# Performance work log

Hardware: AMD Instinct MI355X
Metric: run time of the kernel (lower is better)

The kernel has to match this reference:

```python
"""One inference step of a conditioned hybrid decoder trunk (DEPTH layers) for a prompt group and a sample group sharing one set of weights.

Per layer: adaLN(c) -> RMSNorm -> single combined input projection whose columns feed
  branch A (Conformer convolution module: GLU -> causal depthwise conv width 31 -> LayerNorm -> swish -> pointwise),
  branch B (chunked causal gMLP spatial gating, 8 head groups, chunks of 128 positions),
  and two per-channel sigmoid branch gates; gated merge -> output projection -> adaLN-gated residual;
  then adaLN(c) -> RMSNorm -> PEER product-key expert retrieval (16384 single-neuron experts) -> adaLN-gated residual.
Final RMSNorm.

Inputs:
  x_prompt   (BATCH, SEQ, D_MODEL)            positions 0..SEQ-1
  x_sample   (DEC_BATCH, DEC_SEQ, D_MODEL)    positions PAST_LEN..PAST_LEN+DEC_SEQ-1
  state_conv (DEPTH, DEC_BATCH, CONV_W-1, D_CONV)  last 30 GLU output rows of each running sequence
  c_prompt   (BATCH, D_MODEL), c_sample (DEC_BATCH, D_MODEL)  conditioning vectors
  weights with a leading DEPTH axis, g_final (D_MODEL,)
Returns (y_prompt, y_sample, conv_state_prompt, conv_state_sample, gmlp_v_sample):
  y_prompt          (BATCH, SEQ, D_MODEL)
  y_sample          (DEC_BATCH, DEC_SEQ, D_MODEL)
  conv_state_prompt (DEPTH, BATCH, CONV_W-1, D_CONV)
  conv_state_sample (DEPTH, DEC_BATCH, CONV_W-1, D_CONV)
  gmlp_v_sample     (DEPTH, DEC_BATCH, DEC_SEQ, D_GMLP)  normalised v rows opening the new 128-position chunk
"""
import jax, jax.numpy as jnp
from jax import lax

D_MODEL = 1024
BATCH = 8
SEQ = 2048
DEPTH = 1
DEC_BATCH = 128
DEC_SEQ = 1

D_CONV = D_MODEL // 2
CONV_W = 31
D_GMLP = D_MODEL // 2
GMLP_HEADS = 8
GMLP_HEAD_DIM = D_GMLP // GMLP_HEADS
CHUNK = 128
IN_W = 2 * D_CONV + 2 * D_GMLP + 2 * D_MODEL
PEER_HEADS = 8
N_KEYS = 128
N_EXPERTS = N_KEYS * N_KEYS
D_KEY = 256
TOPK = 16
PEER_BLOCK = 128
EPS = 1e-6


def rmsnorm(x, g):
    xf = x.astype(jnp.float32)
    y = xf * lax.rsqrt(jnp.mean(xf * xf, axis=-1, keepdims=True) + EPS)
    return (y * g.astype(jnp.float32)).astype(x.dtype)


def layernorm(x, g, b):
    xf = x.astype(jnp.float32)
    mu = jnp.mean(xf, axis=-1, keepdims=True)
    var = jnp.mean(jnp.square(xf - mu), axis=-1, keepdims=True)
    y = (xf - mu) * lax.rsqrt(var + EPS)
    return (y * g.astype(jnp.float32) + b.astype(jnp.float32)).astype(x.dtype)


def causal_dwconv(full, w, b):
    y = lax.conv_general_dilated(full, w[:, None, :], window_strides=(1,), padding="VALID",
                                 dimension_numbers=("NWC", "WIO", "NWC"),
                                 feature_group_count=full.shape[-1])
    return y + b


def chunk_spatial_gate(v, w_s, b_s):
    n, s, _ = v.shape
    L = min(CHUNK, s)
    vh = v.reshape(n, s // L, L, GMLP_HEADS, GMLP_HEAD_DIM)
    mask = jnp.tril(jnp.ones((L, L), dtype=bool))
    wm = jnp.where(mask[None], w_s[:, :L, :L], jnp.zeros((), w_s.dtype))
    sg = jnp.einsum("hij,ncjhd->ncihd", wm, vh) + b_s[:, :L].T[None, None, :, :, None]
    return sg.reshape(n, s, D_GMLP)


def peer_block(xb, w_q, k1, k2, u_tab, v_tab):
    tb = xb.shape[0]
    half = D_KEY // 2
    q = (xb @ w_q).reshape(tb, PEER_HEADS, D_KEY)
    s1 = jnp.einsum("thd,nd->thn", q[..., :half], k1)
    s2 = jnp.einsum("thd,nd->thn", q[..., half:], k2)
    sc1, i1 = lax.top_k(s1, TOPK)
    sc2, i2 = lax.top_k(s2, TOPK)
    cand = (sc1[..., :, None] + sc2[..., None, :]).reshape(tb, PEER_HEADS, TOPK * TOPK)
    cid = (i1[..., :, None] * N_KEYS + i2[..., None, :]).reshape(tb, PEER_HEADS, TOPK * TOPK)
    top, pos = lax.top_k(cand, TOPK)
    eid = jnp.take_along_axis(cid, pos, axis=-1).reshape(tb, PEER_HEADS * TOPK)
    g = jax.nn.softmax(top.astype(jnp.float32), axis=-1).astype(xb.dtype).reshape(tb, PEER_HEADS * TOPK)
    act = jax.nn.gelu(jnp.einsum("tnd,td->tn", u_tab[eid], xb), approximate=False)
    return jnp.einsum("tn,tnd->td", g * act, v_tab[eid])


def peer(xn, w_q, k1, k2, u_tab, v_tab):
    n, s, d = xn.shape
    tot = n * s
    nb = -(-tot // PEER_BLOCK)
    t = jnp.pad(xn.reshape(tot, d), ((0, nb * PEER_BLOCK - tot), (0, 0))).reshape(nb, PEER_BLOCK, d)
    out = lax.map(lambda xb: peer_block(xb, w_q, k1, k2, u_tab, v_tab), t)
    return out.reshape(nb * PEER_BLOCK, d)[:tot].reshape(n, s, d)


def layer(x, c, hist, w_ada, b_ada, g_mix, w_in, w_dw, b_dw, g_cn, b_cn, w_conv_out,
          g_v, b_v, w_s, b_s, w_gmlp_out, w_out, g_ffn, w_q, k1, k2, u_tab, v_tab):
    mod = jax.nn.silu(c) @ w_ada + b_ada
    sh1, sc1, gt1, sh2, sc2, gt2 = [m[:, None, :] for m in jnp.split(mod, 6, axis=-1)]
    n = rmsnorm(x, g_mix) * (1 + sc1) + sh1
    z = n @ w_in
    a_lin, a_gate, u, v, g_a, g_b = jnp.split(
        z, [D_CONV, 2 * D_CONV, 2 * D_CONV + D_GMLP, 2 * D_CONV + 2 * D_GMLP,
            2 * D_CONV + 2 * D_GMLP + D_MODEL], axis=-1)
    a = a_lin * jax.nn.sigmoid(a_gate)
    full = jnp.concatenate([hist, a], axis=1)
    new_hist = full[:, full.shape[1] - (CONV_W - 1):]
    a = jax.nn.silu(layernorm(causal_dwconv(full, w_dw, b_dw), g_cn, b_cn)) @ w_conv_out
    v = layernorm(v, g_v, b_v)
    b_br = (u * chunk_spatial_gate(v, w_s, b_s)) @ w_gmlp_out
    m = jax.nn.sigmoid(g_a) * a + jax.nn.sigmoid(g_b) * b_br
    x = x + gt1 * (m @ w_out)
    n2 = rmsnorm(x, g_ffn) * (1 + sc2) + sh2
    x = x + gt2 * peer(n2, w_q, k1, k2, u_tab, v_tab)
    return x, new_hist, v


def setup_inputs(seed: int = 0) -> dict:
    key = jax.random.key(seed)
    ks = jax.random.split(key, 32)

    def nrm(k, shape, scale):
        return scale * jax.random.normal(k, shape, jnp.float32)

    L = DEPTH
    return {
        "x_prompt": nrm(ks[0], (BATCH, SEQ, D_MODEL), 1.0),
        "x_sample": nrm(ks[1], (DEC_BATCH, DEC_SEQ, D_MODEL), 1.0),
        "state_conv": nrm(ks[2], (DEPTH, DEC_BATCH, CONV_W - 1, D_CONV), 0.5),
        "c_prompt": nrm(ks[3], (BATCH, D_MODEL), 1.0),
        "c_sample": nrm(ks[4], (DEC_BATCH, D_MODEL), 1.0),
        "w_ada": nrm(ks[5], (L, D_MODEL, 6 * D_MODEL), 0.5 * D_MODEL ** -0.5),
        "b_ada": nrm(ks[6], (L, 6 * D_MODEL), 0.02),
        "g_mix": 1.0 + nrm(ks[7], (L, D_MODEL), 0.05),
        "w_in": nrm(ks[8], (L, D_MODEL, IN_W), D_MODEL ** -0.5),
        "w_dw": nrm(ks[9], (L, CONV_W, D_CONV), CONV_W ** -0.5),
        "b_dw": nrm(ks[10], (L, D_CONV), 0.02),
        "g_cn": 1.0 + nrm(ks[11], (L, D_CONV), 0.05),
        "b_cn": nrm(ks[12], (L, D_CONV), 0.02),
        "w_conv_out": nrm(ks[13], (L, D_CONV, D_MODEL), D_CONV ** -0.5),
        "g_v": 1.0 + nrm(ks[14], (L, D_GMLP), 0.05),
        "b_v": nrm(ks[15], (L, D_GMLP), 0.02),
        "w_s": nrm(ks[16], (L, GMLP_HEADS, CHUNK, CHUNK), CHUNK ** -0.5),
        "b_s": 1.0 + nrm(ks[17], (L, GMLP_HEADS, CHUNK), 0.1),
        "w_gmlp_out": nrm(ks[18], (L, D_GMLP, D_MODEL), D_GMLP ** -0.5),
        "w_out": nrm(ks[19], (L, D_MODEL, D_MODEL), D_MODEL ** -0.5),
        "g_ffn": 1.0 + nrm(ks[20], (L, D_MODEL), 0.05),
        "w_q": nrm(ks[21], (L, D_MODEL, PEER_HEADS * D_KEY), D_MODEL ** -0.5),
        "k1": nrm(ks[22], (L, N_KEYS, D_KEY // 2), (D_KEY // 2) ** -0.5),
        "k2": nrm(ks[23], (L, N_KEYS, D_KEY // 2), (D_KEY // 2) ** -0.5),
        "u_tab": nrm(ks[24], (L, N_EXPERTS, D_MODEL), D_MODEL ** -0.5),
        "v_tab": nrm(ks[25], (L, N_EXPERTS, D_MODEL), (PEER_HEADS * TOPK) ** -0.5),
        "g_final": 1.0 + nrm(ks[26], (D_MODEL,), 0.05),
    }


def reference(x_prompt, x_sample, state_conv, c_prompt, c_sample, w_ada, b_ada, g_mix, w_in,
              w_dw, b_dw, g_cn, b_cn, w_conv_out, g_v, b_v, w_s, b_s, w_gmlp_out, w_out,
              g_ffn, w_q, k1, k2, u_tab, v_tab, g_final):
    hp, hs = x_prompt, x_sample
    hist_p, hist_s, v_s = [], [], []
    for l in range(DEPTH):
        lp = (w_ada[l], b_ada[l], g_mix[l], w_in[l], w_dw[l], b_dw[l], g_cn[l], b_cn[l],
              w_conv_out[l], g_v[l], b_v[l], w_s[l], b_s[l], w_gmlp_out[l], w_out[l],
              g_ffn[l], w_q[l], k1[l], k2[l], u_tab[l], v_tab[l])
        zero_hist = jnp.zeros((x_prompt.shape[0], CONV_W - 1, D_CONV), x_prompt.dtype)
        hp, hp_hist, _ = layer(hp, c_prompt, zero_hist, *lp)
        hs, hs_hist, hs_v = layer(hs, c_sample, state_conv[l], *lp)
        hist_p.append(hp_hist)
        hist_s.append(hs_hist)
        v_s.append(hs_v)
    y_prompt = rmsnorm(hp, g_final)
    y_sample = rmsnorm(hs, g_final)
    return (y_prompt, y_sample, jnp.stack(hist_p), jnp.stack(hist_s), jnp.stack(v_s))
```

## Files before the change

### kernel.hip

```cpp
#include <hip/hip_runtime.h>
#include <hip/hip_cooperative_groups.h>
#include <cstdio>
#include <cstdint>
namespace cg = cooperative_groups;
namespace pg8 {
#define PG8_LAS __attribute__((address_space(3)))
typedef unsigned short bf16_t;
typedef short bf16x8 __attribute__((ext_vector_type(8)));
typedef float f32x4 __attribute__((ext_vector_type(4)));
typedef unsigned u32x4 __attribute__((ext_vector_type(4)));
constexpr int BM = 256, BK = 64, HALF = 128, HTB = HALF * BK * 2  , STAGE_BYTES = 8 * HTB, NXCD = 8, WGM = 8;

__host__ __device__ __forceinline__ int lds_byte(int r, int c) { const int st = (r >> 4) * 2 + (c >> 5), rr = r & 15, cc = c & 31, ob = rr * 64 + cc * 2; return st * 1024 + (ob ^ (((ob >> 9) & 1) << 5)); }
__host__ __device__ __forceinline__ void stage_rc(int b, int& R, int& C) { const int st = b / 1024, sb = b % 1024, swz = sb ^ (((sb >> 9) & 1) << 5); R = (st >> 1) * 16 + swz / 64; C = (st & 1) * 32 + (swz % 64) / 2; }
__host__ __device__ __forceinline__ int perm32(int rho) { const int n = rho >> 4, i = rho & 15; return 8 * (i >> 2) + 4 * n + (i & 3); }

struct Unit { int pm, pn, kh; };
struct Gemm { const bf16_t* A; const bf16_t* Bt; int M, N, K, lda, ldb; size_t a_tile, b_tile, b_pm; };
__host__ __device__ __forceinline__ Gemm mk_gemm(const bf16_t* A, const bf16_t* Bt, int M, int N, int K, int ld) { Gemm g; g.A = A; g.Bt = Bt; g.M = M; g.N = N; g.K = K; g.lda = ld; g.ldb = ld; g.a_tile = (size_t)256 * ld * 2; g.b_tile = (size_t)256 * ld * 2; g.b_pm = 0; return g; }

struct StaticOrder {
    int nM, nN, nwg, G, c;
    __host__ __device__ void init(int M, int N, int G_, int c_) { nM = M / BM; nN = N / BM; nwg = nM * nN; G = G_; c = c_; }
    __host__ __device__ bool next(int i, Unit& u) const {
// ... 4 lines not shown
    }
    __device__ __forceinline__ void a_ready(const Unit&) const {}
    __device__ __forceinline__ void done(const Unit&) const {}
};
struct SplitOrder : StaticOrder {
    __host__ __device__ bool next(int i, Unit& u) const { if (!StaticOrder::next(i >> 1, u)) return false; u.kh = i & 1; return true; }
};
struct KSplitOrder { int nN, ns, G, c;
    __host__ __device__ void init(int N, int nsplit, int G_, int c_) { nN = N / BM; ns = nsplit; G = G_; c = c_; }
    __host__ __device__ bool next(int i, Unit& u) const { const long L = (long)i * G + c; if (L >= (long)nN * ns) return false; u.pm = 0; u.pn = (int)(L / ns); u.kh = (int)(L % ns); return true; }
    __device__ __forceinline__ void a_ready(const Unit&) const {}
    __device__ __forceinline__ void done(const Unit&) const {}
};
__device__ __forceinline__ unsigned cvt_pk_bf16(float lo, float hi) { unsigned r; asm volatile("v_cvt_pk_bf16_f32 %0, %1, %2" : "=v"(r) : "v"(lo), "v"(hi)); return r; }
template <class Epi, class Sched>
__device__ __forceinline__ void gemm_phase(PG8_LAS unsigned char* lds, const Gemm g, const Sched& S, const Epi& E) {
    const int tid = threadIdx.x, wid = __builtin_amdgcn_readfirstlane(tid >> 6), lane = tid & 63, wr = wid >> 2, wc = wid & 3, fr = lane & 15, fq = lane >> 4;
    const int K = g.K, LDA = g.lda, LDB = g.ldb, nt = K / BK;
    unsigned voffA[2], voffB[2];
#pragma unroll
    for (int i = 0; i < 2; ++i) { int R, C; stage_rc(tid * 16 + i * 8192, R, C); const int Rb = Epi::PERM ? ((R & ~31) + perm32(R & 31)) : R;
        voffA[i] = (unsigned)(R * LDA + C) * 2u; voffB[i] = (unsigned)(Rb * LDB + C) * 2u; }
    const size_t kstep = (size_t)(BK * 2);
    const size_t hstepA = (size_t)HALF * LDA * 2, hstepB = (size_t)HALF * LDB * 2;
    const size_t tA = g.a_tile, tB = g.b_tile, tBm = g.b_pm;
    const unsigned ldsw = (unsigned)wid * 1024u;
    const int aoff = lds_byte(wr * 64 + fr, fq * 8), boff = lds_byte(wc * 32 + fr, fq * 8);
#define PG8_SA(b, h) (((b) * 2 + (h)) * HTB)
#define PG8_SB(b, h) ((4 + (b) * 2 + (h)) * HTB)
#define PG8_STAGE(bufoff, gbase, voff) do { _Pragma("unroll") for (int _i = 0; _i < 2; ++_i) \
        __builtin_amdgcn_global_load_lds((const unsigned*)((const char*)(gbase) + (voff)[_i]), (PG8_LAS unsigned*)(lds + (bufoff) + ldsw + _i * 8192), 16, 0, 0); } while (0)
#define PG8_LDA(dst, b, h) do { _Pragma("unroll") for (int m = 0; m < 4; ++m) _Pragma("unroll") for (int k = 0; k < 2; ++k) dst[m][k] = *(const PG8_LAS bf16x8*)(lds + PG8_SA(b, h) + aoff + m * 2048 + k * 1024); } while (0)
#define PG8_LDB(dst, b, h) do { _Pragma("unroll") for (int n = 0; n < 2; ++n) _Pragma("unroll") for (int k = 0; k < 2; ++k) dst[n][k] = *(const PG8_LAS bf16x8*)(lds + PG8_SB(b, h) + boff + n * 2048 + k * 1024); } while (0)
#define PG8_MMA(ai, bj, At, Bt) do { __builtin_amdgcn_s_setprio(1); _Pragma("unroll") for (int m = 0; m < 4; ++m) _Pragma("unroll") for (int n = 0; n < 2; ++n) _Pragma("unroll") for (int k = 0; k < 2; ++k) \
        acc[ai][bj][m][n] = __builtin_amdgcn_mfma_f32_16x16x32_bf16(Bt[n][k], At[m][k], acc[ai][bj][m][n], 0, 0, 0); __builtin_amdgcn_s_setprio(0); } while (0)
#define PG8_WAIT_V(n) asm volatile("s_waitcnt vmcnt(" #n ")" ::: "memory")
#define PG8_WAIT_L(n) asm volatile("s_waitcnt lgkmcnt(" #n ")" ::: "memory")
#define PG8_BAR __builtin_amdgcn_s_barrier()
#define PG8_SCHED __builtin_amdgcn_sched_barrier(0)
    Unit cur, nxt; int ui = 0;
    if (!S.next(0, cur)) return;
    f32x4 acc[2][2][4][2];
#pragma unroll
    for (int a = 0; a < 2; ++a)
#pragma unroll
        for (int b = 0; b < 2; ++b)
#pragma unroll
            for (int m = 0; m < 4; ++m)
#pragma unroll
                for (int n = 0; n < 2; ++n) acc[a][b][m][n] = (f32x4){0.f, 0.f, 0.f, 0.f};
    bf16x8 At[4][2], B0[2][2], B1[2][2];
    const char* cA = (const char*)g.A + (size_t)cur.pm * tA + (size_t)cur.kh * K * 2; const char* cB = (const char*)g.Bt + (size_t)cur.pn * tB + (size_t)cur.pm * tBm + (size_t)cur.kh * K * 2;
    S.a_ready(cur);
    PG8_STAGE(PG8_SB(0, 0), cB, voffB); PG8_STAGE(PG8_SA(0, 0), cA, voffA); PG8_STAGE(PG8_SB(0, 1), cB + hstepB, voffB); PG8_STAGE(PG8_SA(0, 1), cA + hstepA, voffA);
    if (wr == 1) PG8_BAR;
    PG8_WAIT_V(4); PG8_BAR;
    PG8_STAGE(PG8_SB(1, 0), cB + kstep, voffB); PG8_STAGE(PG8_SA(1, 0), cA + kstep, voffA); PG8_STAGE(PG8_SB(1, 1), cB + hstepB + kstep, voffB);
    PG8_WAIT_V(6); PG8_BAR;
    for (;;) {
        const bool has_next = S.next(ui + 1, nxt);
        const char* nA = has_next ? (const char*)g.A + (size_t)nxt.pm * tA + (size_t)nxt.kh * K * 2 : cA; const char* nB = has_next ? (const char*)g.Bt + (size_t)nxt.pn * tB + (size_t)nxt.pm * tBm + (size_t)nxt.kh * K * 2 : cB;
        for (int t = 0; t < nt; t += 2) {
            const bool last = (t == nt - 2);
            const char* a1 = cA + (size_t)(t + 1) * kstep;
            const char* a2 = last ? nA : cA + (size_t)(t + 2) * kstep; const char* b2 = last ? nB : cB + (size_t)(t + 2) * kstep;
            const char* a3 = a2 + kstep; const char* b3 = b2 + kstep;
            if (last && has_next) S.a_ready(nxt);
            PG8_LDB(B0, 0, 0); PG8_SCHED; PG8_LDA(At, 0, 0); PG8_STAGE(PG8_SA(1, 1), a1 + hstepA, voffA);
            PG8_WAIT_L(8); PG8_BAR; PG8_WAIT_L(0); PG8_MMA(0, 0, At, B0); PG8_BAR; PG8_SCHED;
            PG8_LDB(B1, 0, 1); PG8_STAGE(PG8_SB(0, 0), b2, voffB);
            PG8_BAR; PG8_WAIT_L(0); PG8_MMA(0, 1, At, B1); PG8_BAR;
            PG8_LDA(At, 0, 1); PG8_STAGE(PG8_SA(0, 0), a2, voffA);
            PG8_BAR; PG8_WAIT_L(0); PG8_MMA(1, 0, At, B0); PG8_BAR; PG8_SCHED;
            PG8_STAGE(PG8_SB(0, 1), b2 + hstepB, voffB);
            PG8_WAIT_V(6); PG8_BAR; PG8_MMA(1, 1, At, B1); PG8_BAR;
            PG8_LDB(B0, 1, 0); PG8_SCHED; PG8_LDA(At, 1, 0); PG8_STAGE(PG8_SA(0, 1), a2 + hstepA, voffA);
            PG8_WAIT_L(8); PG8_BAR; PG8_WAIT_L(0); PG8_MMA(0, 0, At, B0); PG8_BAR; PG8_SCHED;
            PG8_LDB(B1, 1, 1); PG8_STAGE(PG8_SB(1, 0), b3, voffB);
            PG8_BAR; PG8_WAIT_L(0); PG8_MMA(0, 1, At, B1); PG8_BAR;
            PG8_LDA(At, 1, 1); PG8_STAGE(PG8_SA(1, 0), a3, voffA);
            PG8_BAR; PG8_WAIT_L(0); PG8_MMA(1, 0, At, B0); PG8_BAR; PG8_SCHED;
            PG8_STAGE(PG8_SB(1, 1), b3 + hstepB, voffB);
            PG8_WAIT_V(6); PG8_BAR; PG8_MMA(1, 1, At, B1); PG8_BAR;
        }
        if (wr == 0) PG8_BAR;
        if constexpr (Epi::HAS_MID) { if (cur.kh == 0) E.mid(acc, cur, wr, wc, fr, fq); else E(acc, cur, wr, wc, fr, fq); } else E(acc, cur, wr, wc, fr, fq);
        if (!has_next) break;
        if (!(Epi::HAS_MID && nxt.kh == 1)) {
#pragma unroll
        for (int a = 0; a < 2; ++a)
#pragma unroll
            for (int b = 0; b < 2; ++b)
#pragma unroll
                for (int m = 0; m < 4; ++m)
#pragma unroll
                    for (int n = 0; n < 2; ++n) acc[a][b][m][n] = (f32x4){0.f, 0.f, 0.f, 0.f};
        }
        cur = nxt; cA = nA; cB = nB; ++ui;
        if (wr == 1) PG8_BAR;
    }
    PG8_WAIT_V(0);
    PG8_BAR;
#undef PG8_SA
#undef PG8_SB
#undef PG8_STAGE
#undef PG8_LDA
#undef PG8_LDB
#undef PG8_MMA
#undef PG8_WAIT_V
#undef PG8_WAIT_L
#undef PG8_BAR
#undef PG8_SCHED
}
}

using pg8::f32x4; using pg8::u32x4; using pg8::bf16x8; using pg8::bf16_t; using pg8::cvt_pk_bf16; using pg8::Unit;
#define LAS __attribute__((address_space(3)))
typedef unsigned u32x2 __attribute__((ext_vector_type(2)));
typedef int i32x4 __attribute__((ext_vector_type(4)));

constexpr int T_P = 16384, T_ALL = 16512, MP = 16640, DM = 1024, MODW = 6144;
constexpr float EPS = 1e-6f;
constexpr size_t KiB = 1024, MiB = 1024 * 1024;
constexpr size_t WS_MOD = 1 * MiB, WS_CS = 4608 * KiB, WS_KBLK = 5 * MiB, WS_WINT = 6 * MiB, WS_WCGT = 14 * MiB, WS_WOUTT = 16 * MiB, WS_WQT = 18 * MiB,
    WS_R1 = 22 * MiB, WS_R2 = WS_R1 + 33280 * KiB, WS_R3 = WS_R2 + 66560 * KiB, WS_R4 = WS_R3 + 33280 * KiB, WS_R5 = WS_R4 + 16640 * KiB, WS_END = WS_R3 + 133120 * KiB;
constexpr size_t OUT_YS = (size_t)T_P * DM, OUT_CSP = OUT_YS + 128 * 1024, OUT_CSS = OUT_CSP + 8 * 30 * 512, OUT_GV = OUT_CSS + 128 * 30 * 512;
constexpr int LDS_MAIN = 512 * 136 * 2, LDS_BYTES = LDS_MAIN + 16;
constexpr int NPH = 15;
constexpr size_t MODP_STRIDE = (size_t)136 * 6144;
constexpr size_t WS_CNT2 = 16384, WS_CTL_BYTES = 16384 + 8 * 256, WS_EID = 6 * MiB, WS_GATE = 11 * MiB, WS_PART = WS_R3, WS_SUMSQ = WS_R3 + 66 * MiB, WS_CF = WS_R3 + 68 * MiB, WS_WQN = WS_R3 + 12 * MiB, WS_MODP = WS_R2;
#ifndef PH_MASK
#define PH_MASK 0x7FFF
#endif
#define PHON(k) (((PH_MASK) >> (k)) & 1)
#ifndef REPEAT_MASK
#define REPEAT_MASK 0
// ... 127 lines not shown
    static constexpr bool PERM = true, AFTER_DRAIN = false, HAS_MID = false;
    bf16_t* q;
    __device__ __forceinline__ void operator()(const f32x4 (&acc)[2][2][4][2], const Unit& u, int wr, int wc, int fr, int fq) const {
        const int row0 = u.pm * 256 + wr * 64 + fr, cw = wc * 32 + 8 * fq;
#pragma unroll
        for (int ai = 0; ai < 2; ++ai)
#pragma unroll
            for (int m = 0; m < 4; ++m) { const size_t r = row0 + ai * 128 + m * 16;
#pragma unroll
                for (int bj = 0; bj < 2; ++bj) *(u32x4*)(q + r * 2048 + u.pn * 256 + bj * 128 + cw) = pack8(acc[ai][bj][m][0], acc[ai][bj][m][1]); }
    }
};
struct EpiS {
    static constexpr bool PERM = false, AFTER_DRAIN = false, HAS_MID = false;
    float* sc;
    __device__ __forceinline__ void operator()(const f32x4 (&acc)[2][2][4][2], const Unit& u, int wr, int wc, int fr, int fq) const {
        const int row0 = u.pm * 256 + wr * 64 + fr, col0 = wc * 32 + 4 * fq;
#pragma unroll
        for (int ai = 0; ai < 2; ++ai)
#pragma unroll
            for (int m = 0; m < 4; ++m) { const size_t r = row0 + ai * 128 + m * 16;
#pragma unroll
                for (int bj = 0; bj < 2; ++bj)
#pragma unroll
                    for (int n = 0; n < 2; ++n) *(f32x4*)(sc + (r >> 5) * 8192 + (size_t)((col0 + n * 16) >> 2) * 256 + (bj * 32 + (r & 31)) * 4) = acc[ai][bj][m][n]; }
    }
};

struct EpiW {
    static constexpr bool PERM = true, AFTER_DRAIN = false, HAS_MID = false;
    bf16_t* w;
    __device__ __forceinline__ void operator()(const f32x4 (&acc)[2][2][4][2], const Unit& u, int wr, int wc, int fr, int fq) const {
        const int row0 = u.pm * 256 + wr * 64 + fr, cw = wc * 32 + 8 * fq;
#pragma unroll
        for (int ai = 0; ai < 2; ++ai)
#pragma unroll
            for (int m = 0; m < 4; ++m) { const size_t r = row0 + ai * 128 + m * 16;
#pragma unroll
                for (int bj = 0; bj < 2; ++bj) *(u32x4*)(w + r * 1024 + u.pn * 256 + bj * 128 + cw) = pack8(acc[ai][bj][m][0], acc[ai][bj][m][1]); }
    }
};
struct EpiS2 {
    static constexpr bool PERM = false, AFTER_DRAIN = false, HAS_MID = false;
    float* sc;
    __device__ __forceinline__ void operator()(const f32x4 (&acc)[2][2][4][2], const Unit& u, int wr, int wc, int fr, int fq) const {
        float* base = sc + (size_t)(u.pm * 8 + u.pn) * 65536; const int tl0 = wr * 64 + fr, j0 = wc * 32 + 4 * fq;
#pragma unroll
        for (int ai = 0; ai < 2; ++ai)
#pragma unroll
            for (int m = 0; m < 4; ++m) { const int tl = tl0 + ai * 128 + m * 16;
#pragma unroll
                for (int bj = 0; bj < 2; ++bj)
#pragma unroll
                    for (int n = 0; n < 2; ++n) __builtin_nontemporal_store(acc[ai][bj][m][n], (f32x4*)(base + (size_t)((j0 + n * 16) >> 2) * 2048 + bj * 1024 + tl * 4)); }
    }
};
__device__ __forceinline__ int winmap(int n) { if (n < 512) return ((n >> 7) << 8) + (n & 127); if (n < 1024) { const int ch = n - 512; return ((ch >> 7) << 8) + 128 + (ch & 127); } return n; }
__device__ __forceinline__ void transpose_item(const float* __restrict__ W, int N, bf16_t* WT, int ldt, int koff, bool remap, LAS float* scr, int item, int lane) {
    const int nblk = N >> 5, kb = item / nblk, nb = item - kb * nblk, k0 = 64 * kb, n0 = 32 * nb;
#pragma unroll 16
    for (int i = 0; i < 32; ++i) { const int kk = 2 * i + (lane >> 5); scr[kk * 33 + (lane & 31)] = __builtin_nontemporal_load(W + (size_t)(k0 + kk) * N + n0 + (lane & 31)); }
    LDS_WAIT();
    const int c = lane & 7;
#pragma unroll
    for (int j = 0; j < 4; ++j) { const int n = (lane >> 3) + 8 * j; const LAS float* s = scr + (8 * c) * 33 + n;
        u32x4 o; o.x = cvt_pk_bf16(s[0 * 33], s[1 * 33]); o.y = cvt_pk_bf16(s[2 * 33], s[3 * 33]); o.z = cvt_pk_bf16(s[4 * 33], s[5 * 33]); o.w = cvt_pk_bf16(s[6 * 33], s[7 * 33]);
        int nd = n0 + n; if (remap) nd = winmap(nd);
        *(u32x4*)(WT + (size_t)nd * ldt + koff + k0 + 8 * c) = o; }
    LDS_WAIT();
}
template <int PART> __device__ __forceinline__ void phase0(const Params& P, PG8_LAS unsigned char* lds, int lane, int wave, int gw, int NGW) {
    LAS float* scr = (LAS float*)(lds + wave * 8704);
    unsigned char* ws = P.ws;
    constexpr int I_ADA = 16 * 192, I_IN = 16 * 128, I_CO = 8 * 32, I_GO = 8 * 32, I_OUT = 16 * 32, I_Q = 16 * 64, I_KB = 256, I_CS = 256;
    if constexpr (PART == 0) {
        constexpr int I_QN = 1024;
        for (int it = gw; it < I_ADA + I_KB + I_CS + I_QN; it += NGW) {
            int r = it;
            if (r < I_ADA) { transpose_item(ARG(w_ada), MODW, (bf16_t*)(ws + WS_R3), 1024, 0, false, scr, r, lane); continue; } r -= I_ADA;
            if (r < I_KB) {
                const int n = r, c0 = 4 * lane; f32x4 v = (f32x4){0.f, 0.f, 0.f, 0.f};
                if (n < 128 && c0 < 128) v = *(const f32x4*)(ARG(k1) + n * 128 + c0);
                if (n >= 128 && c0 >= 128) v = *(const f32x4*)(ARG(k2) + (n - 128) * 128 + c0 - 128);
                u32x2 o; o.x = cvt_pk_bf16(v[0], v[1]); o.y = cvt_pk_bf16(v[2], v[3]);
                *(u32x2*)((bf16_t*)(ws + WS_KBLK) + n * 256 + c0) = o; continue; } r -= I_KB;
            if (r >= I_CS) { r -= I_CS; const float* src = ARG(w_q) + (size_t)r * 2048; bf16_t* dst = (bf16_t*)(ws + WS_WQN) + (size_t)r * 2048;
#pragma unroll
                for (int j = 0; j < 8; ++j) { const f32x4 v = *(const f32x4*)(src + 4 * lane + 256 * j); u32x2 o; o.x = cvt_pk_bf16(v[0], v[1]); o.y = cvt_pk_bf16(v[2], v[3]); *(u32x2*)(dst + 4 * lane + 256 * j) = o; }
                continue; }
            {
                const float* src = r < 8 ? ARG(c_prompt) + (size_t)r * DM : (r < 136 ? ARG(c_sample) + (size_t)(r - 8) * DM : nullptr);
#pragma unroll
                for (int j = 0; j < 4; ++j) { const int c0 = 4 * lane + 256 * j; f32x4 v = (f32x4){0.f, 0.f, 0.f, 0.f};
                    if (src) { v = *(const f32x4*)(src + c0);
#pragma unroll
                        for (int e = 0; e < 4; ++e) v[e] = v[e] * sigm(v[e]); }
                    u32x2 o; o.x = cvt_pk_bf16(v[0], v[1]); o.y = cvt_pk_bf16(v[2], v[3]);
                    *(u32x2*)((bf16_t*)(ws + WS_CS) + (size_t)r * DM + c0) = o; }
            }
        }
    } else {
        for (int it = gw; it < I_IN + I_CO + I_GO + I_OUT; it += NGW) {
            int r = it;
            if (r < I_IN) { transpose_item(ARG(w_in), 4096, (bf16_t*)(ws + WS_WINT), 1024, 0, true, scr, r, lane); continue; } r -= I_IN;
            if (r < I_CO) { transpose_item(ARG(w_conv_out), 1024, (bf16_t*)(ws + WS_WCGT), 1024, 0, false, scr, r, lane); continue; } r -= I_CO;
            if (r < I_GO) { transpose_item(ARG(w_gmlp_out), 1024, (bf16_t*)(ws + WS_WCGT), 1024, 512, false, scr, r, lane); continue; } r -= I_GO;
            transpose_item(ARG(w_out), 1024, (bf16_t*)(ws + WS_WOUTT), 1024, 0, false, scr, r, lane);
        }
    }
}
struct WaveItems { int q, extra, stride, nk; int gw, NGW;
    __device__ __forceinline__ WaveItems(int NIT, int gw_, int NGW_) : gw(gw_), NGW(NGW_) { q = NIT / NGW_; extra = NIT - q * NGW_; stride = extra ? NGW_ / extra : 1; nk = q + ((extra && gw_ % stride == 0 && gw_ / stride < extra) ? 1 : 0); }
    __device__ __forceinline__ int item(int k) const { return k < q ? gw + k * NGW : q * NGW + gw / stride; } };
template <bool SECOND> __device__ __forceinline__ void norm_rows(const Params& P, bf16_t* dst, int lane, int gw, int NGW) {
// ... 303 lines not shown
__device__ __forceinline__ void convert_tables(const Params& P, int lane, int gw, int NGW) {
    const float* utab = ARG(u_tab); const float* vtab = ARG(v_tab);
    for (int rb = gw * 4; rb < 32768; rb += NGW * 4) {
        const bool isv = rb >= 16384; const int row0 = rb & 16383;
        const float* src = (isv ? vtab : utab) + (size_t)row0 * DM;
        f32x4 v[4][4]; float am[4];
#pragma unroll
        for (int i = 0; i < 4; ++i) { am[i] = 0.f;
#pragma unroll
            for (int j = 0; j < 4; ++j) { v[i][j] = __builtin_nontemporal_load((const f32x4*)(src + (size_t)i * DM + 4 * lane + 256 * j)); am[i] = fmaxf(am[i], fmaxf(fmaxf(fabsf(v[i][j][0]), fabsf(v[i][j][1])), fmaxf(fabsf(v[i][j][2]), fabsf(v[i][j][3])))); } }
#pragma unroll
        for (int o = 1; o < 64; o <<= 1) {
#pragma unroll
            for (int i = 0; i < 4; ++i) am[i] = fmaxf(am[i], __shfl_xor(am[i], o)); }
#pragma unroll
        for (int i = 0; i < 4; ++i) {
            float sc = 1.0f;
            if (am[i] > 0.f) sc = __uint_as_float(__float_as_uint(448.0f / am[i]) & 0x7F800000u);
            sc = fminf(fmaxf(sc, 1.0e-30f), 1.0e30f);
            u32x4 w;
#pragma unroll
            for (int j = 0; j < 4; ++j) { int p = 0; p = __builtin_amdgcn_cvt_pk_fp8_f32(v[i][j][0] * sc, v[i][j][1] * sc, p, false); p = __builtin_amdgcn_cvt_pk_fp8_f32(v[i][j][2] * sc, v[i][j][3] * sc, p, true); w[j] = (unsigned)p; }
#pragma unroll
            for (int j = 0; j < 4; ++j) *(unsigned*)(P.ws + (isv ? WS_V8 : WS_U8) + (size_t)(2 * j + (lane >> 5)) * (2 * MiB) + (size_t)(row0 + i) * 128 + ((4 * lane) & 127)) = w[j];
            if (lane == 0) ((float*)(P.ws + WS_SU))[2 * (row0 + i) + (isv ? 1 : 0)] = 1.0f / sc;
        }
    }
}
#define DPPF(v, ctrl) __uint_as_float((unsigned)__builtin_amdgcn_update_dpp(0, (int)__float_as_uint(v), (ctrl), 0xf, 0xf, true))
#define PEER_EIDS() const u32x4 ea_ = *(const u32x4*)(eid + (size_t)t * 128 + g * 16), eb_ = *(const u32x4*)(eid + (size_t)t * 128 + g * 16 + 8); \
        const unsigned ew[8] = {ea_.x, ea_.y, ea_.z, ea_.w, eb_.x, eb_.y, eb_.z, eb_.w}; int e0 = 0, e1 = 0; \
        _Pragma("unroll") for (int i = 0; i < 16; ++i) { const int ei = (int)((i & 1) ? (ew[i >> 1] >> 16) : (ew[i >> 1] & 0xffffu)); if (i < 8) e0 = ((i & 7) == p) ? ei : e0; else e1 = ((i & 7) == p) ? ei : e1; }
#define PEER_EI(i) ((size_t)(((i) & 1) ? (ew[(i) >> 1] >> 16) : (ew[(i) >> 1] & 0xffffu)))
__device__ __forceinline__ void peer_a(const Params& P, int lane, int x, int wx, int NW) {
    const unsigned char* u8 = P.ws + WS_U8 + (size_t)x * (2 * MiB); const float* su = (const float*)(P.ws + WS_SU);
    const unsigned short* eid = (const unsigned short*)(P.ws + WS_EID); const bf16_t* n2b = (const bf16_t*)(P.ws + WS_R1); float* part = (float*)(P.ws + WS_PART);
    const int g = lane >> 3, p = lane & 7;
    for (int t = wx; t < T_ALL; t += NW) {
        const u32x4 na = *(const u32x4*)(n2b + (size_t)t * DM + x * 128 + p * 16), nb = *(const u32x4*)(n2b + (size_t)t * DM + x * 128 + p * 16 + 8);
        const unsigned nw[8] = {na.x, na.y, na.z, na.w, nb.x, nb.y, nb.z, nb.w}; f32x2 n2[8];
#pragma unroll
        for (int k = 0; k < 8; ++k) n2[k] = (f32x2){bf_lo(nw[k]), bf_hi(nw[k])};
        PEER_EIDS();
        u32x4 ur[16];
#pragma unroll
        for (int i = 0; i < 16; ++i) ur[i] = *(const u32x4*)(u8 + PEER_EI(i) * 128 + p * 16);
        float k0 = 0.f, k1 = 0.f;
#pragma unroll
        for (int i = 0; i < 16; ++i) { f32x2 dp = (f32x2){0.f, 0.f};
#pragma unroll
            for (int k = 0; k < 4; ++k) { const f32x2 lo = __builtin_amdgcn_cvt_pk_f32_fp8((int)ur[i][k], false), hi = __builtin_amdgcn_cvt_pk_f32_fp8((int)ur[i][k], true); dp += lo * n2[2 * k]; dp += hi * n2[2 * k + 1]; }
            float d = dp.x + dp.y; d += DPPF(d, 0xB1); d += DPPF(d, 0x4E); d += DPPF(d, 0x141);
            if (i & 1) k1 = ((i >> 1) == p) ? d : k1; else k0 = ((i >> 1) == p) ? d : k0; }
        __builtin_nontemporal_store(cvt_pk_bf16(k0, k1), (unsigned*)part + ((size_t)t * 8 + x) * 64 + g * 8 + p);
    }
}
__device__ __forceinline__ void peer_a2(const Params& P, int lane, int gw, int NGW) {
    const float* part = (const float*)(P.ws + WS_PART); const float* gate = (const float*)(P.ws + WS_GATE); const float* sv = (const float*)(P.ws + WS_SV); const float* su = (const float*)(P.ws + WS_SU);
    const unsigned short* eid = (const unsigned short*)(P.ws + WS_EID); float* cfo = (float*)(P.ws + WS_CF);
    const WaveItems wi(T_ALL, gw, NGW);
    for (int k_ = 0; k_ < wi.nk; ++k_) { const int t = wi.item(k_);
        float d0 = 0.f, d1 = 0.f;
#pragma unroll
        for (int xx = 0; xx < 8; ++xx) { const unsigned w = __builtin_nontemporal_load((const unsigned*)part + ((size_t)t * 8 + xx) * 64 + lane); d0 += bf_lo(w); d1 += bf_hi(w); }
        const unsigned ew = ((const unsigned*)eid)[(size_t)t * 64 + lane]; const int ea = (int)(ew & 0xffffu), eb = (int)(ew >> 16); const f32x2 sa = *(const f32x2*)(su + 2 * ea), sb = *(const f32x2*)(su + 2 * eb); const float s0 = sa.y, s1 = sb.y;
        d0 *= sa.x; d1 *= sb.x;
        const f32x2 gg = *(const f32x2*)(gate + (size_t)t * 128 + 2 * lane);
        *(f32x2*)(cfo + (size_t)t * 128 + 2 * lane) = (f32x2){gg.x * 0.5f * d0 * (1.0f + erff(d0 * 0.70710678118654752f)) * s0, gg.y * 0.5f * d1 * (1.0f + erff(d1 * 0.70710678118654752f)) * s1};
    }
}
__device__ __forceinline__ void peer_b(const Params& P, LAS float* cfbuf, int lane, int x, int wx, int NW) {
    const unsigned char* v8 = P.ws + WS_V8 + (size_t)x * (2 * MiB); const float* sv = (const float*)(P.ws + WS_SV);
    const unsigned short* eid = (const unsigned short*)(P.ws + WS_EID); const float* cfi = (const float*)(P.ws + WS_CF);
    const float* mod = (const float*)(P.ws + WS_MOD); float* sumsq = (float*)(P.ws + WS_SUMSQ);
    const int g = lane >> 3, p = lane & 7;
    for (int t = wx; t < T_ALL; t += NW) {
        PEER_EIDS();
        u32x4 vr[16];
#pragma unroll
        for (int i = 0; i < 16; ++i) vr[i] = *(const u32x4*)(v8 + PEER_EI(i) * 128 + p * 16);
        const float cf0 = cfi[(size_t)t * 128 + g * 16 + p], cf1 = cfi[(size_t)t * 128 + g * 16 + 8 + p];
        cfbuf[g * 16 + p] = cf0; cfbuf[g * 16 + 8 + p] = cf1;
        asm volatile("s_waitcnt lgkmcnt(0)" ::: "memory");
        f32x4 cfr[4];
#pragma unroll
        for (int k = 0; k < 4; ++k) cfr[k] = *(const LAS f32x4*)(cfbuf + g * 16 + 4 * k);
        asm volatile("s_waitcnt lgkmcnt(0)" ::: "memory");
        f32x2 acc[8];
#pragma unroll
        for (int k = 0; k < 8; ++k) acc[k] = (f32x2){0.f, 0.f};
#pragma unroll
        for (int i = 0; i < 16; ++i) { const float cf = cfr[i >> 2][i & 3]; const f32x2 cfv = (f32x2){cf, cf};
#pragma unroll
            for (int k = 0; k < 4; ++k) { const f32x2 lo = __builtin_amdgcn_cvt_pk_f32_fp8((int)vr[i][k], false), hi = __builtin_amdgcn_cvt_pk_f32_fp8((int)vr[i][k], true); acc[2 * k] += cfv * lo; acc[2 * k + 1] += cfv * hi; } }
        f32x2 r4[4], r2[2], r1;
#pragma unroll
        for (int k = 0; k < 4; ++k) { const f32x2 keep = (lane & 8) ? acc[k + 4] : acc[k], send = (lane & 8) ? acc[k] : acc[k + 4]; r4[k] = keep + (f32x2){DPPF(send.x, 0x128), DPPF(send.y, 0x128)}; }
#pragma unroll
        for (int k = 0; k < 2; ++k) { const f32x2 keep = (lane & 16) ? r4[k + 2] : r4[k], send = (lane & 16) ? r4[k] : r4[k + 2]; r2[k] = keep + (f32x2){__shfl_xor(send.x, 16), __shfl_xor(send.y, 16)}; }
        { const f32x2 keep = (lane & 32) ? r2[1] : r2[0], send = (lane & 32) ? r2[0] : r2[1]; r1 = keep + (f32x2){__shfl_xor(send.x, 32), __shfl_xor(send.y, 32)}; }
        const int col = x * 128 + p * 16 + 2 * (((lane >> 3) & 1) * 4 + ((lane >> 4) & 1) * 2 + ((lane >> 5) & 1));
        __builtin_nontemporal_store(cvt_pk_bf16(r1.x, r1.y), (unsigned*)((bf16_t*)(P.ws + WS_R1) + (size_t)t * DM + col));
    }
}
__device__ __forceinline__ void peer_c(const Params& P, int lane, int gw, int NGW) {
    const float* mod = (const float*)(P.ws + WS_MOD); const bf16_t* po = (const bf16_t*)(P.ws + WS_R1); const float* gfin = ARG(g_final);
    const WaveItems wi(T_ALL, gw, NGW);
    for (int k_ = 0; k_ < wi.nk; ++k_) { const int t = wi.item(k_);
        float* xr = P.out + (size_t)t * DM; const float* gt = mod + (size_t)modrow(t) * MODW + 5120;
        f32x4 x2[4]; float ss = 0.f;
#pragma unroll
        for (int j = 0; j < 4; ++j) { const int c0 = 4 * lane + 256 * j; const u32x2 d = __builtin_nontemporal_load((const u32x2*)(po + (size_t)t * DM + c0));
            x2[j] = __builtin_nontemporal_load((const f32x4*)(xr + c0)) + *(const f32x4*)(gt + c0) * (f32x4){bf_lo(d.x), bf_hi(d.x), bf_lo(d.y), bf_hi(d.y)};
            ss += (x2[j][0] * x2[j][0] + x2[j][1] * x2[j][1]) + (x2[j][2] * x2[j][2] + x2[j][3] * x2[j][3]); }
        const float rstd = rsqrtf(wave_sum(ss) * (1.0f / DM) + EPS);
#pragma unroll
        for (int j = 0; j < 4; ++j) { const int c0 = 4 * lane + 256 * j; __builtin_nontemporal_store(x2[j] * rstd * *(const f32x4*)(gfin + c0), (f32x4*)(xr + c0)); }
    }
}
template <int NF> __device__ __forceinline__ void wave_mma(const bf16_t* Ap, const bf16_t* const (&Bp)[NF], int K, f32x4 (&acc)[NF]) {
#pragma unroll 8
    for (int k = 0; k < K; k += 32) { const bf16x8 a = *(const bf16x8*)(Ap + k);
#pragma unroll
        for (int f = 0; f < NF; ++f) { const bf16x8 b = *(const bf16x8*)(Bp[f] + k); acc[f] = __builtin_amdgcn_mfma_f32_16x16x32_bf16(b, a, acc[f], 0, 0, 0); } }
}
__device__ __forceinline__ u32x2 pack4(f32x4 v) { u32x2 o; o.x = cvt_pk_bf16(v[0], v[1]); o.y = cvt_pk_bf16(v[2], v[3]); return o; }
__device__ __forceinline__ void sample_z(const Params& P, int lane, int gw, int NGW) {
    const int fr = lane & 15, fq = lane >> 4; unsigned char* ws = P.ws;
    const bf16_t* A = (const bf16_t*)(ws + WS_R1) + (size_t)T_P * 1024; const bf16_t* W = (const bf16_t*)(ws + WS_WINT);
    for (int it = gw; it < 1792; it += NGW) {
        if (it < 256) { const int cf = it >> 3, rf = it & 7, ch0 = 16 * cf; const size_t r = (size_t)T_P + 16 * rf + fr;
            const bf16_t* Ap = A + (size_t)(16 * rf + fr) * 1024 + 8 * fq;
            const bf16_t* const Bp[2] = {W + (size_t)(winmap(ch0) + fr) * 1024 + 8 * fq, W + (size_t)(winmap(512 + ch0) + fr) * 1024 + 8 * fq};
            f32x4 acc[2] = {(f32x4){0.f, 0.f, 0.f, 0.f}, (f32x4){0.f, 0.f, 0.f, 0.f}};
            wave_mma<2>(Ap, Bp, 1024, acc);
            f32x4 o;
#pragma unroll
            for (int e = 0; e < 4; ++e) o[e] = acc[0][e] * sigm(acc[1][e]);
            *(f32x4*)((float*)(ws + WS_R3) + r * 512 + ch0 + 4 * fq) = o;
        } else { const int it2 = it - 256, cf = it2 >> 3, rf = it2 & 7, n0 = 1024 + 16 * cf; const size_t r = (size_t)T_P + 16 * rf + fr;
            const bf16_t* Ap = A + (size_t)(16 * rf + fr) * 1024 + 8 * fq;
            const bf16_t* const Bp[1] = {W + (size_t)(n0 + fr) * 1024 + 8 * fq};
            f32x4 acc[1] = {(f32x4){0.f, 0.f, 0.f, 0.f}};
            wave_mma<1>(Ap, Bp, 1024, acc);
            if (n0 < 1536) *(u32x2*)((bf16_t*)(ws + WS_R4) + r * 512 + (n0 - 1024) + 4 * fq) = pack4(acc[0]);
            else if (n0 < 2048) *(f32x4*)((float*)(ws + WS_R5) + r * 512 + (n0 - 1536) + 4 * fq) = acc[0];
            else { f32x4 sg;
#pragma unroll
                for (int e = 0; e < 4; ++e) sg[e] = sigm(acc[0][e]);
                bf16_t* gdst = (bf16_t*)(ws + WS_R2) + (n0 < 3072 ? (size_t)0 : (size_t)MP * 1024);
                *(u32x2*)(gdst + r * 1024 + ((n0 - 2048) & 1023) + 4 * fq) = pack4(sg); }
        }
    }
}
__device__ __forceinline__ void sample_m(const Params& P, int lane, int gw, int NGW) {
// ... 226 lines not shown
```

Measured before the change: 950.1 us.

## Coarsen GEMM mainloop barrier phases and drop nontemporal hints on scratch traffic

The GEMM main loop is reorganised from eight half-phases to four. Each phase now loads both B fragments, waits once on vmem and LDS, and issues two MMA groups between a single pair of barriers, which cuts barrier and waitcnt overhead. Several nontemporal loads and stores on workspace buffers (score scratch, weight transpose, PEER partials and R1) become ordinary accesses, so re-read data can stay in cache. The trade-offs are coarser overlap between global staging and MFMA, different vmcnt thresholds that must still match the staging order, and more register pressure from holding both B fragments.

```diff
diff --git a/kernel.hip b/kernel.hip
--- a/kernel.hip
+++ b/kernel.hip
@@ -80,9 +80,9 @@
     bf16x8 At[4][2], B0[2][2], B1[2][2];
     const char* cA = (const char*)g.A + (size_t)cur.pm * tA + (size_t)cur.kh * K * 2; const char* cB = (const char*)g.Bt + (size_t)cur.pn * tB + (size_t)cur.pm * tBm + (size_t)cur.kh * K * 2;
     S.a_ready(cur);
-    PG8_STAGE(PG8_SB(0, 0), cB, voffB); PG8_STAGE(PG8_SA(0, 0), cA, voffA); PG8_STAGE(PG8_SB(0, 1), cB + hstepB, voffB); PG8_STAGE(PG8_SA(0, 1), cA + hstepA, voffA);
+    PG8_STAGE(PG8_SB(0, 0), cB, voffB); PG8_STAGE(PG8_SB(0, 1), cB + hstepB, voffB); PG8_STAGE(PG8_SA(0, 0), cA, voffA); PG8_STAGE(PG8_SA(0, 1), cA + hstepA, voffA);
     if (wr == 1) PG8_BAR;
-    PG8_WAIT_V(4); PG8_BAR;
+    PG8_WAIT_V(2); PG8_BAR;
     PG8_STAGE(PG8_SB(1, 0), cB + kstep, voffB); PG8_STAGE(PG8_SA(1, 0), cA + kstep, voffA); PG8_STAGE(PG8_SB(1, 1), cB + hstepB + kstep, voffB);
     PG8_WAIT_V(6); PG8_BAR;
     for (;;) {
@@ -94,22 +94,14 @@
             const char* a2 = last ? nA : cA + (size_t)(t + 2) * kstep; const char* b2 = last ? nB : cB + (size_t)(t + 2) * kstep;
             const char* a3 = a2 + kstep; const char* b3 = b2 + kstep;
             if (last && has_next) S.a_ready(nxt);
-            PG8_LDB(B0, 0, 0); PG8_SCHED; PG8_LDA(At, 0, 0); PG8_STAGE(PG8_SA(1, 1), a1 + hstepA, voffA);
-            PG8_WAIT_L(8); PG8_BAR; PG8_WAIT_L(0); PG8_MMA(0, 0, At, B0); PG8_BAR; PG8_SCHED;
-            PG8_LDB(B1, 0, 1); PG8_STAGE(PG8_SB(0, 0), b2, voffB);
-            PG8_BAR; PG8_WAIT_L(0); PG8_MMA(0, 1, At, B1); PG8_BAR;
-            PG8_LDA(At, 0, 1); PG8_STAGE(PG8_SA(0, 0), a2, voffA);
-            PG8_BAR; PG8_WAIT_L(0); PG8_MMA(1, 0, At, B0); PG8_BAR; PG8_SCHED;
-            PG8_STAGE(PG8_SB(0, 1), b2 + hstepB, voffB);
-            PG8_WAIT_V(6); PG8_BAR; PG8_MMA(1, 1, At, B1); PG8_BAR;
-            PG8_LDB(B0, 1, 0); PG8_SCHED; PG8_LDA(At, 1, 0); PG8_STAGE(PG8_SA(0, 1), a2 + hstepA, voffA);
-            PG8_WAIT_L(8); PG8_BAR; PG8_WAIT_L(0); PG8_MMA(0, 0, At, B0); PG8_BAR; PG8_SCHED;
-            PG8_LDB(B1, 1, 1); PG8_STAGE(PG8_SB(1, 0), b3, voffB);
-            PG8_BAR; PG8_WAIT_L(0); PG8_MMA(0, 1, At, B1); PG8_BAR;
-            PG8_LDA(At, 1, 1); PG8_STAGE(PG8_SA(1, 0), a3, voffA);
-            PG8_BAR; PG8_WAIT_L(0); PG8_MMA(1, 0, At, B0); PG8_BAR; PG8_SCHED;
-            PG8_STAGE(PG8_SB(1, 1), b3 + hstepB, voffB);
-            PG8_WAIT_V(6); PG8_BAR; PG8_MMA(1, 1, At, B1); PG8_BAR;
+            PG8_LDB(B0, 0, 0); PG8_LDB(B1, 0, 1); PG8_SCHED; PG8_LDA(At, 0, 0); PG8_STAGE(PG8_SA(1, 1), a1 + hstepA, voffA);
+            PG8_WAIT_V(8); PG8_WAIT_L(0); PG8_BAR; PG8_MMA(0, 0, At, B0); PG8_MMA(0, 1, At, B1); PG8_BAR; PG8_SCHED;
+            PG8_LDA(At, 0, 1); PG8_STAGE(PG8_SB(0, 0), b2, voffB); PG8_STAGE(PG8_SB(0, 1), b2 + hstepB, voffB); PG8_STAGE(PG8_SA(0, 0), a2, voffA);
+            PG8_WAIT_V(8); PG8_WAIT_L(0); PG8_BAR; PG8_MMA(1, 0, At, B0); PG8_MMA(1, 1, At, B1); PG8_BAR; PG8_SCHED;
+            PG8_LDB(B0, 1, 0); PG8_LDB(B1, 1, 1); PG8_SCHED; PG8_LDA(At, 1, 0); PG8_STAGE(PG8_SA(0, 1), a2 + hstepA, voffA);
+            PG8_WAIT_V(8); PG8_WAIT_L(0); PG8_BAR; PG8_MMA(0, 0, At, B0); PG8_MMA(0, 1, At, B1); PG8_BAR; PG8_SCHED;
+            PG8_LDA(At, 1, 1); PG8_STAGE(PG8_SB(1, 0), b3, voffB); PG8_STAGE(PG8_SB(1, 1), b3 + hstepB, voffB); PG8_STAGE(PG8_SA(1, 0), a3, voffA);
+            PG8_WAIT_V(8); PG8_WAIT_L(0); PG8_BAR; PG8_MMA(1, 0, At, B0); PG8_MMA(1, 1, At, B1); PG8_BAR; PG8_SCHED;
         }
         if (wr == 0) PG8_BAR;
         if constexpr (Epi::HAS_MID) { if (cur.kh == 0) E.mid(acc, cur, wr, wc, fr, fq); else E(acc, cur, wr, wc, fr, fq); } else E(acc, cur, wr, wc, fr, fq);
@@ -343,14 +335,14 @@
 #pragma unroll
                 for (int bj = 0; bj < 2; ++bj)
 #pragma unroll
-                    for (int n = 0; n < 2; ++n) __builtin_nontemporal_store(acc[ai][bj][m][n], (f32x4*)(base + (size_t)((j0 + n * 16) >> 2) * 2048 + bj * 1024 + tl * 4)); }
+                    for (int n = 0; n < 2; ++n) *(f32x4*)(base + (size_t)((j0 + n * 16) >> 2) * 2048 + bj * 1024 + tl * 4) = acc[ai][bj][m][n]; }
     }
 };
 __device__ __forceinline__ int winmap(int n) { if (n < 512) return ((n >> 7) << 8) + (n & 127); if (n < 1024) { const int ch = n - 512; return ((ch >> 7) << 8) + 128 + (ch & 127); } return n; }
 __device__ __forceinline__ void transpose_item(const float* __restrict__ W, int N, bf16_t* WT, int ldt, int koff, bool remap, LAS float* scr, int item, int lane) {
     const int nblk = N >> 5, kb = item / nblk, nb = item - kb * nblk, k0 = 64 * kb, n0 = 32 * nb;
 #pragma unroll 16
-    for (int i = 0; i < 32; ++i) { const int kk = 2 * i + (lane >> 5); scr[kk * 33 + (lane & 31)] = __builtin_nontemporal_load(W + (size_t)(k0 + kk) * N + n0 + (lane & 31)); }
+    for (int i = 0; i < 32; ++i) { const int kk = 2 * i + (lane >> 5); scr[kk * 33 + (lane & 31)] = W[(size_t)(k0 + kk) * N + n0 + (lane & 31)]; }
     LDS_WAIT();
     const int c = lane & 7;
 #pragma unroll
@@ -760,7 +752,7 @@
             for (int k = 0; k < 4; ++k) { const f32x2 lo = __builtin_amdgcn_cvt_pk_f32_fp8((int)ur[i][k], false), hi = __builtin_amdgcn_cvt_pk_f32_fp8((int)ur[i][k], true); dp += lo * n2[2 * k]; dp += hi * n2[2 * k + 1]; }
             float d = dp.x + dp.y; d += DPPF(d, 0xB1); d += DPPF(d, 0x4E); d += DPPF(d, 0x141);
             if (i & 1) k1 = ((i >> 1) == p) ? d : k1; else k0 = ((i >> 1) == p) ? d : k0; }
-        __builtin_nontemporal_store(cvt_pk_bf16(k0, k1), (unsigned*)part + ((size_t)t * 8 + x) * 64 + g * 8 + p);
+        *((unsigned*)part + ((size_t)t * 8 + x) * 64 + g * 8 + p) = cvt_pk_bf16(k0, k1);
     }
 }
 __device__ __forceinline__ void peer_a2(const Params& P, int lane, int gw, int NGW) {
@@ -770,7 +762,7 @@
     for (int k_ = 0; k_ < wi.nk; ++k_) { const int t = wi.item(k_);
         float d0 = 0.f, d1 = 0.f;
 #pragma unroll
-        for (int xx = 0; xx < 8; ++xx) { const unsigned w = __builtin_nontemporal_load((const unsigned*)part + ((size_t)t * 8 + xx) * 64 + lane); d0 += bf_lo(w); d1 += bf_hi(w); }
+        for (int xx = 0; xx < 8; ++xx) { const unsigned w = ((const unsigned*)part)[((size_t)t * 8 + xx) * 64 + lane]; d0 += bf_lo(w); d1 += bf_hi(w); }
         const unsigned ew = ((const unsigned*)eid)[(size_t)t * 64 + lane]; const int ea = (int)(ew & 0xffffu), eb = (int)(ew >> 16); const f32x2 sa = *(const f32x2*)(su + 2 * ea), sb = *(const f32x2*)(su + 2 * eb); const float s0 = sa.y, s1 = sb.y;
         d0 *= sa.x; d1 *= sb.x;
         const f32x2 gg = *(const f32x2*)(gate + (size_t)t * 128 + 2 * lane);
@@ -808,7 +800,7 @@
         for (int k = 0; k < 2; ++k) { const f32x2 keep = (lane & 16) ? r4[k + 2] : r4[k], send = (lane & 16) ? r4[k] : r4[k + 2]; r2[k] = keep + (f32x2){__shfl_xor(send.x, 16), __shfl_xor(send.y, 16)}; }
         { const f32x2 keep = (lane & 32) ? r2[1] : r2[0], send = (lane & 32) ? r2[0] : r2[1]; r1 = keep + (f32x2){__shfl_xor(send.x, 32), __shfl_xor(send.y, 32)}; }
         const int col = x * 128 + p * 16 + 2 * (((lane >> 3) & 1) * 4 + ((lane >> 4) & 1) * 2 + ((lane >> 5) & 1));
-        __builtin_nontemporal_store(cvt_pk_bf16(r1.x, r1.y), (unsigned*)((bf16_t*)(P.ws + WS_R1) + (size_t)t * DM + col));
+        *(unsigned*)((bf16_t*)(P.ws + WS_R1) + (size_t)t * DM + col) = cvt_pk_bf16(r1.x, r1.y);
     }
 }
 __device__ __forceinline__ void peer_c(const Params& P, int lane, int gw, int NGW) {
```

After: 946.1 us. No clear change (-0.4%).
